# Kernel optimization log

Measured on AMD Instinct MI355X. Metric: run time of the kernel, lower is better.

The kernel has to match this reference:

```python
import math
import jax
import jax.numpy as jnp
from jax import lax

D_MODEL = 1024
BATCH = 1
SEQ = 16384
DEPTH = 4

N_BRANCHES = 4
A_HEADS = 4
A_HEAD_DIM = 64
A_WIDTH = A_HEADS * A_HEAD_DIM
A_CHUNK = 64
B_PAIRS = ((128, 1), (512, 4), (2048, 16))
B_GROUPS = len(B_PAIRS)
B_HEADS = 4
B_HEAD_DIM = 64
B_WIDTH = B_HEADS * B_HEAD_DIM
B_QKV_WIDTH = B_GROUPS * B_WIDTH
C_HEADS = 4
C_HEAD_DIM = 64
C_WIDTH = C_HEADS * C_HEAD_DIM
C_CONV = 5
C_CHUNK = 64
D_Q_HEADS = 8
D_KV_HEADS = 2
D_HEAD_DIM = 64
D_Q_WIDTH = D_Q_HEADS * D_HEAD_DIM
D_KV_WIDTH = D_KV_HEADS * D_HEAD_DIM
D_WINDOW = 128
D_BLOCK = 128
ROPE_THETA = 10000.0
D_FF = 2816
N_EXPERTS = 8
TOP_K = 2
D_FF_EXPERT = 1408
MOE_BLOCK = 128
N_DENSE = (DEPTH + 1) // 2
N_MOE = DEPTH // 2
DEEPNORM_ALPHA = (2 * DEPTH) ** 0.25
DEEPNORM_BETA = (8 * DEPTH) ** -0.25
LN_EPS = 1e-5

IN_SEGMENTS = (
    ('gates', N_BRANCHES * D_MODEL),
    ('a_q', A_WIDTH), ('a_k', A_WIDTH), ('a_v', A_WIDTH), ('a_o', A_WIDTH),
    ('a_if', 2 * 2 * A_HEADS),
    ('b_q', B_QKV_WIDTH), ('b_k', B_QKV_WIDTH), ('b_v', B_QKV_WIDTH),
    ('c_qkv', 3 * C_WIDTH), ('c_gate', C_WIDTH), ('c_beta', 2 * C_HEADS), ('c_decay', 2 * C_HEADS),
    ('d_q', D_Q_WIDTH), ('d_k', D_KV_WIDTH), ('d_v', D_KV_WIDTH),
)
N_IN = sum(size for _, size in IN_SEGMENTS)


F32 = jnp.float32


def split_columns(proj):
    parts = {}
    off = 0
    for name, size in IN_SEGMENTS:
        parts[name] = proj[..., off:off + size]
        off += size
    return parts


def layer_norm(x, w, b):
    xf = x.astype(F32)
    mu = xf.mean(-1, keepdims=True)
    var = jnp.square(xf - mu).mean(-1, keepdims=True)
    return ((xf - mu) * lax.rsqrt(var + LN_EPS) * w.astype(F32) + b.astype(F32)).astype(x.dtype)


def rope_tables(seq_len, dim):
    inv_freq = ROPE_THETA ** (-jnp.arange(0, dim, 2, dtype=F32) / dim)
    ang = jnp.arange(seq_len, dtype=F32)[:, None] * inv_freq[None, :]
    return jnp.cos(ang), jnp.sin(ang)


def apply_rope(t, cos, sin):
    t = t.astype(F32)
    half = t.shape[-1] // 2
    t1, t2 = t[..., :half], t[..., half:]
    c = cos[None, :, None, :]
    s = sin[None, :, None, :]
    return jnp.concatenate([t1 * c - t2 * s, t2 * c + t1 * s], axis=-1)


def banded_attention(q, k, v, half_window, block, sink=None):
    Bn, T, Hq, Dh = q.shape
    Hkv = k.shape[2]
    G = Hq // Hkv
    nb = -(-T // block)
    Tp = nb * block
    pad = Tp - T
    qb = jnp.pad(q.astype(F32), ((0, 0), (0, pad), (0, 0), (0, 0))).reshape(Bn, nb, block, Hkv, G, Dh)
    kp = jnp.pad(k.astype(F32), ((0, 0), (block, pad + block), (0, 0), (0, 0))).reshape(Bn, nb + 2, block, Hkv, Dh)
    vp = jnp.pad(v.astype(F32), ((0, 0), (block, pad + block), (0, 0), (0, 0))).reshape(Bn, nb + 2, block, Hkv, Dh)
    kw = jnp.concatenate([kp[:, :-2], kp[:, 1:-1], kp[:, 2:]], axis=2)
    vw = jnp.concatenate([vp[:, :-2], vp[:, 1:-1], vp[:, 2:]], axis=2)
    qpos = jnp.arange(Tp).reshape(nb, block)
    kpos = (jnp.arange(nb)[:, None] - 1) * block + jnp.arange(3 * block)[None, :]
    valid = ((jnp.abs(qpos[:, :, None] - kpos[:, None, :]) <= half_window)
             & (kpos[:, None, :] >= 0) & (kpos[:, None, :] < T))
    s = jnp.einsum('bnqhgd,bnkhd->bnhgqk', qb, kw) * (Dh ** -0.5)
    s = jnp.where(valid[None, :, None, None], s, -jnp.inf)
    m = s.max(-1)
    if sink is not None:
        sink_b = sink.astype(F32).reshape(Hkv, G)[None, None, :, :, None]
        m = jnp.maximum(m, sink_b)
    p = jnp.exp(s - m[..., None])
    l = p.sum(-1)
    if sink is not None:
        l = l + jnp.exp(sink_b - m)
    acc = jnp.einsum('bnhgqk,bnkhd->bnqhgd', p, vw).reshape(Bn, Tp, Hq, Dh)[:, :T]
    m = m.transpose(0, 1, 4, 2, 3).reshape(Bn, Tp, Hq)[:, :T]
    l = l.transpose(0, 1, 4, 2, 3).reshape(Bn, Tp, Hq)[:, :T]
    return acc, m, l


def dilated_attention(q, k, v, window, dilation):
    Bn, S = q.shape[0], q.shape[1]
    half = window // (2 * dilation)
    sub = S // dilation

    def to_strided(t):
        rest = t.shape[2:]
        return t.reshape((Bn, sub, dilation) + rest).swapaxes(1, 2).reshape((Bn * dilation, sub) + rest)

    def from_strided(t):
        rest = t.shape[2:]
        return t.reshape((Bn, dilation, sub) + rest).swapaxes(1, 2).reshape((Bn, S) + rest)

    acc, m, l = banded_attention(to_strided(q), to_strided(k), to_strided(v), half, half)
    return from_strided(acc), from_strided(m), from_strided(l)


def mlstm_chunkwise(q, k, v, i_pre, log_f):
    Bn, H, S, Dh = q.shape
    L = A_CHUNK
    N = S // L
    q = q.reshape(Bn, H, N, L, Dh)
    k = k.reshape(Bn, H, N, L, Dh)
    v = v.reshape(Bn, H, N, L, Dh)
    ig = i_pre.reshape(Bn, H, N, L)
    b = jnp.cumsum(log_f.reshape(Bn, H, N, L), axis=-1)
    causal = jnp.tril(jnp.ones((L, L), bool))
    d_log = jnp.where(causal, b[..., :, None] - b[..., None, :] + ig[..., None, :], -jnp.inf)
    m_intra = d_log.max(-1)
    w_qk = jnp.exp(d_log - m_intra[..., None]) * jnp.einsum('bhntd,bhnsd->bhnts', q, k)
    intra_num = jnp.einsum('bhnts,bhnsd->bhntd', w_qk, v)
    intra_den = w_qk.sum(-1)
    b_last = b[..., -1]
    s_log = b_last[..., None] - b + ig
    m_chunk = s_log.max(-1)
    s_w = jnp.exp(s_log - m_chunk[..., None])
    c_chunk = jnp.einsum('bhnsd,bhnse->bhnde', k * s_w[..., None], v)
    n_chunk = jnp.einsum('bhns,bhnsd->bhnd', s_w, k)

    def step(carry, inp):
        c, n, m = carry
        bl, mc, cc, nc = inp
        m_new = jnp.maximum(bl + m, mc)
        dec = jnp.exp(bl + m - m_new)
        gain = jnp.exp(mc - m_new)
        c_new = dec[..., None, None] * c + gain[..., None, None] * cc
        n_new = dec[..., None] * n + gain[..., None] * nc
        return (c_new, n_new, m_new), (c, n, m)

    init = (jnp.zeros((Bn, H, Dh, Dh), F32), jnp.zeros((Bn, H, Dh), F32), jnp.zeros((Bn, H), F32))
    xs = (jnp.moveaxis(b_last, 2, 0), jnp.moveaxis(m_chunk, 2, 0),
          jnp.moveaxis(c_chunk, 2, 0), jnp.moveaxis(n_chunk, 2, 0))
    _, (c_prev, n_prev, m_prev) = lax.scan(step, init, xs)
    c_prev = jnp.moveaxis(c_prev, 0, 2)
    n_prev = jnp.moveaxis(n_prev, 0, 2)
    m_prev = jnp.moveaxis(m_prev, 0, 2)
    inter_log = b + m_prev[..., None]
    m_t = jnp.maximum(inter_log, m_intra)
    a_inter = jnp.exp(inter_log - m_t)
    a_intra = jnp.exp(m_intra - m_t)
    num = (a_inter[..., None] * jnp.einsum('bhntd,bhnde->bhnte', q, c_prev)
           + a_intra[..., None] * intra_num)
    den = a_inter * jnp.einsum('bhntd,bhnd->bhnt', q, n_prev) + a_intra * intra_den
    h = num / jnp.maximum(jnp.abs(den), jnp.exp(-m_t))[..., None]
    return h.reshape(Bn, H, S, Dh)


def gated_delta_chunkwise(q, k, v, beta, g):
    Bn, H, S, Dk = q.shape
    Dv = v.shape[-1]
    L = C_CHUNK
    N = S // L
    q = q.reshape(Bn, H, N, L, Dk)
    k = k.reshape(Bn, H, N, L, Dk)
    v = v.reshape(Bn, H, N, L, Dv)
    beta = beta.reshape(Bn, H, N, L)
    gc = jnp.cumsum(g.reshape(Bn, H, N, L), axis=-1)
    incl = jnp.tril(jnp.ones((L, L), bool))
    strict = jnp.tril(jnp.ones((L, L), bool), -1)
    decay = jnp.exp(jnp.where(incl, gc[..., :, None] - gc[..., None, :], -jnp.inf))
    k_beta = k * beta[..., None]
    a_strict = jnp.where(strict, jnp.einsum('bhnid,bhnjd->bhnij', k_beta, k) * decay, 0.0)
    rhs = jnp.concatenate([v * beta[..., None], k_beta * jnp.exp(gc)[..., None]], axis=-1)
    sol = lax.linalg.triangular_solve(a_strict, rhs, left_side=True, lower=True, unit_diagonal=True)
    u, w = sol[..., :Dv], sol[..., Dv:]
    attn = jnp.where(incl, jnp.einsum('bhnid,bhnjd->bhnij', q, k) * decay, 0.0)
    g_last = gc[..., -1]
    k_dec = k * jnp.exp(g_last[..., None] - gc)[..., None]

    def step(state, inp):
        u_n, w_n, kd_n, dl_n = inp
        v_new = u_n - jnp.einsum('bhld,bhde->bhle', w_n, state)
        new_state = dl_n[..., None, None] * state + jnp.einsum('bhld,bhle->bhde', kd_n, v_new)
        return new_state, (state, v_new)

    init = jnp.zeros((Bn, H, Dk, Dv), F32)
    xs = (jnp.moveaxis(u, 2, 0), jnp.moveaxis(w, 2, 0), jnp.moveaxis(k_dec, 2, 0),
          jnp.moveaxis(jnp.exp(g_last), 2, 0))
    _, (s_prev, v_new) = lax.scan(step, init, xs)
    s_prev = jnp.moveaxis(s_prev, 0, 2)
    v_new = jnp.moveaxis(v_new, 0, 2)
    o = (jnp.einsum('bhnld,bhnde->bhnle', q * jnp.exp(gc)[..., None], s_prev)
         + jnp.einsum('bhnij,bhnje->bhnie', attn, v_new))
    return o.reshape(Bn, H, S, Dv)


def flip_seq(t):
    return jnp.flip(t, axis=2)


def mlstm_branch(p, gate_bias, norm_w):
    Bn, S, _ = p['a_q'].shape
    to_heads = lambda t: t.astype(F32).reshape(Bn, S, A_HEADS, A_HEAD_DIM).transpose(0, 2, 1, 3)
    q = to_heads(p['a_q'])
    k = to_heads(p['a_k']) * (A_HEAD_DIM ** -0.5)
    v = to_heads(p['a_v'])
    gp = p['a_if'].astype(F32).reshape(Bn, S, 2, 2, A_HEADS) + gate_bias.astype(F32)
    gp = gp.transpose(2, 3, 0, 4, 1)
# ... rest of the reference not shown
```

## Files before the change

### kernel.hip

```cpp
#include <hip/hip_runtime.h>
#include <hip/hip_cooperative_groups.h>
#include <cstdio>
namespace cg = cooperative_groups;

typedef _Float16 h16;
typedef h16 h8v __attribute__((ext_vector_type(8)));
typedef h16 h4v __attribute__((ext_vector_type(4)));
typedef float f4v __attribute__((ext_vector_type(4)));
typedef float f16v __attribute__((ext_vector_type(16)));
typedef unsigned int u4v __attribute__((ext_vector_type(4)));
#define DI __device__ __forceinline__

constexpr int SEQ = 16384, DM = 1024, NIN = 9248, NSM = 5120;
constexpr int LDH = 72;
constexpr float ALPHA = 1.6817928305074290f;
constexpr int NSLOT = 34816;
constexpr int HALF_LDS = 58368;
constexpr int LDS_BYTES = 147456;
constexpr int MLD = 68;

constexpr size_t OFF_X16 = 0;
constexpr size_t OFF_WSM = OFF_X16 + (size_t)SEQ * DM * 2;
constexpr size_t OFF_WG = OFF_WSM + (size_t)NSM * 1024 * 2;
constexpr size_t OFF_WBR = OFF_WG + (size_t)4096 * 1024 * 2;
// ... 40 lines not shown
};

DI int otid() { int t = threadIdx.x & 255; asm volatile("" : "+v"(t)); return t; }
DI int otid512() { int t = threadIdx.x; asm volatile("" : "+v"(t)); return t; }
DI float sigmoid_(float x) { return 1.f / (1.f + __expf(-x)); }
DI float silu_(float x) { return x / (1.f + __expf(-x)); }
DI float softplus_(float x) { return x > 20.f ? x : log1pf(__expf(x)); }
DI float logsigmoid_(float x) { return fminf(x, 0.f) - log1pf(__expf(-fabsf(x))); }
DI f4v mfma16(h8v a, h8v b, f4v c) { return __builtin_amdgcn_mfma_f32_16x16x32_f16(a, b, c, 0, 0, 0); }
DI f16v mfma32(h8v a, h8v b, f16v c) { return __builtin_amdgcn_mfma_f32_32x32x16_f16(a, b, c, 0, 0, 0); }
DI float wave_incl_sum(float v, int lane) {
#pragma unroll
  for (int o = 1; o < 64; o <<= 1) { float t = __shfl_up(v, o); if (lane >= o) v += t; }
  return v;
}
DI float wave_incl_max(float v, int lane) {
#pragma unroll
  for (int o = 1; o < 64; o <<= 1) { float t = __shfl_up(v, o); if (lane >= o) v = fmaxf(v, t); }
  return v;
}
DI float wave_max(float v) {
#pragma unroll
  for (int o = 32; o >= 1; o >>= 1) v = fmaxf(v, __shfl_xor(v, o));
  return v;
}
DI float wave_sum(float v) {
#pragma unroll
  for (int o = 32; o >= 1; o >>= 1) v += __shfl_xor(v, o);
  return v;
}
DI float grp16_sum(float v) { v += __shfl_xor(v, 1); v += __shfl_xor(v, 2); v += __shfl_xor(v, 4); v += __shfl_xor(v, 8); return v; }
DI float grp16_max(float v) { v = fmaxf(v, __shfl_xor(v, 1)); v = fmaxf(v, __shfl_xor(v, 2)); v = fmaxf(v, __shfl_xor(v, 4)); v = fmaxf(v, __shfl_xor(v, 8)); return v; }

DI void mm64(const h16* A, const h16* B, f4v (&acc)[4], int w, int lane) {
  const int r = lane & 15, q = lane >> 4;
#pragma unroll
  for (int s = 0; s < 2; ++s) {
    h8v a = *(const h8v*)&A[(16 * w + r) * LDH + 32 * s + 8 * q];
#pragma unroll
    for (int nt = 0; nt < 4; ++nt) {
      h8v b = *(const h8v*)&B[(16 * nt + r) * LDH + 32 * s + 8 * q];
      acc[nt] = mfma16(a, b, acc[nt]);
    }
  }
}
DI h8v perm_frag(const h16* img, int row, int s, int q) {
  h4v lo = *(const h4v*)&img[row * LDH + 32 * s + 4 * q];
  h4v hi = *(const h4v*)&img[row * LDH + 32 * s + 16 + 4 * q];
  return __builtin_shufflevector(lo, hi, 0, 1, 2, 3, 4, 5, 6, 7);
}
DI h8v pack8(f4v a, f4v b) {
  h8v r;
  r[0] = (h16)a[0]; r[1] = (h16)a[1]; r[2] = (h16)a[2]; r[3] = (h16)a[3];
  r[4] = (h16)b[0]; r[5] = (h16)b[1]; r[6] = (h16)b[2]; r[7] = (h16)b[3];
  return r;
}
DI void st_h4(h16* p, f4v v) { h4v o; o[0] = (h16)v[0]; o[1] = (h16)v[1]; o[2] = (h16)v[2]; o[3] = (h16)v[3]; *(h4v*)p = o; }

DI void conv_unit(const float* __restrict__ src, int ld, int col0, int k0, h16* __restrict__ dst, int K, int n0, h16* lds) {
  const int t = otid();
  __syncthreads();
  {
    const int c = t & 31, kq = t >> 5;
#pragma unroll
    for (int i = 0; i < 8; ++i) {
      int kk = kq + 8 * i;
      lds[c * LDH + kk] = (h16)src[(size_t)(k0 + kk) * ld + col0 + c];
    }
  }
  __syncthreads();
  {
    const int c = t >> 3, ks = (t & 7) * 8;
    *(u4v*)&dst[(size_t)(n0 + c) * K + k0 + ks] = *(const u4v*)&lds[c * LDH + ks];
  }
}

DI int map_small(int n) {
  if (n < 1024) return 4096 + n;
  if (n < 3328) return 5136 + (n - 1024);
  if (n < 4352) return 7440 + (n - 3328);
  return 8480 + (n - 4352);
}

DI void phase_convert(const Params& p, int l, int bid, int nb, h16* lds) {
  asm volatile("" : "+v"(bid));
  unsigned char* ws = p.ws;
  const float* win = p.w_in + (size_t)l * 1024 * NIN;
  const int jj = l >> 1;
  const bool moe = (l & 1);
  const int nffn = moe ? 8 * 2112 : (2816 + 1408);
  const int total = 2560 + 2048 + 640 + 512 + nffn;
  for (int u = bid; u < total; u += nb) {
    int v = u;
    const float* src; int ld, col0, k0, K, n0; h16* dst;
    if (v < 2560) { n0 = (v >> 4) * 32; k0 = (v & 15) * 64; col0 = map_small(n0); src = win; ld = NIN; K = 1024; dst = (h16*)(ws + OFF_WSM); }
    else if ((v -= 2560) < 2048) { n0 = (v >> 4) * 32; k0 = (v & 15) * 64; col0 = n0; src = win; ld = NIN; K = 1024; dst = (h16*)(ws + OFF_WG); }
    else if ((v -= 2048) < 640) {
      int b, kt;
      if (v < 384) { b = v >> 7; v &= 127; kt = 4; } else { b = 3; v -= 384; kt = 8; }
      n0 = (v / kt) * 32; k0 = (v % kt) * 64; K = kt * 64;
      const float* base = (b == 0) ? p.w_br_a : (b == 1) ? p.w_br_b : (b == 2) ? p.w_br_c : p.w_br_d;
      src = base + (size_t)l * K * 1024; ld = 1024; col0 = n0; dst = (h16*)(ws + OFF_WBR) + (size_t)b * 262144;
    }
    else if ((v -= 640) < 512) { n0 = (v >> 4) * 32; k0 = (v & 15) * 64; col0 = n0; src = p.w_out + (size_t)l * 1024 * 1024; ld = 1024; K = 1024; dst = (h16*)(ws + OFF_WOUT); }
    else {
      v -= 512;
      if (!moe) {
        if (v < 2816) {
          int nbk = v >> 4; k0 = (v & 15) * 64; n0 = nbk * 32; col0 = (nbk >> 1) * 32;
          src = ((nbk & 1) ? p.ffn_w3 : p.ffn_w1) + (size_t)jj * 1024 * 2816; ld = 2816; K = 1024; dst = (h16*)(ws + OFF_WFF);
        } else {
          v -= 2816; n0 = (v / 44) * 32; k0 = (v % 44) * 64; col0 = n0; K = 2816;
          src = p.ffn_w2 + (size_t)jj * 2816 * 1024; ld = 1024; dst = (h16*)(ws + OFF_WFF) + (size_t)5632 * 1024;
        }
      } else {
        int e = v / 2112; v -= e * 2112;
        if (v < 1408) {
          int nbk = v >> 4; k0 = (v & 15) * 64; n0 = nbk * 32; col0 = (nbk >> 1) * 32;
          src = ((nbk & 1) ? p.moe_w3 : p.moe_w1) + (size_t)(jj * 8 + e) * 1024 * 1408; ld = 1408; K = 1024;
          dst = (h16*)(ws + OFF_WFF) + (size_t)e * 2816 * 1024;
        } else {
          v -= 1408; n0 = (v / 22) * 32; k0 = (v % 22) * 64; col0 = n0; K = 1408;
          src = p.moe_w2 + (size_t)(jj * 8 + e) * 1408 * 1024; ld = 1024;
          dst = (h16*)(ws + OFF_WFF) + (size_t)8 * 2816 * 1024 + (size_t)e * 1024 * 1408;
        }
      }
    }
    conv_unit(src, ld, col0, k0, dst, K, n0, lds);
  }
  if (moe) {
    int* cnt = (int*)(ws + MOE_CNT);
    int* st = (int*)(ws + MOE_ST);
    const int gt = bid * 256 + otid(), gs = nb * 256;
    if (gt < 64) cnt[gt] = 0;
    #pragma unroll 1
    for (int i = gt; i < NSLOT; i += gs) st[i] = 0;
  }
}

DI void phase_init(const Params& p, int bid, int nb) {
  asm volatile("" : "+v"(bid));
  float* rc = (float*)(p.ws + OFF_ROPE);
  float* rs = rc + (size_t)SEQ * 32;
  const int gt = bid * 256 + otid(), gs = nb * 256;
  #pragma unroll 1
  for (int i = gt; i < SEQ * 32; i += gs) {
    int pos = i >> 5, d = i & 31;
    float inv = (float)pow(10000.0, -(double)d / 32.0);
    float ang = (float)pos * inv;
    rc[i] = cosf(ang); rs[i] = sinf(ang);
  }
  h16* x16 = (h16*)(p.ws + OFF_X16);
  #pragma unroll 1
  for (int i = gt; i < SEQ * DM / 4; i += gs) {
    float4 v = ((const float4*)p.x)[i];
    h4v o; o[0] = (h16)v.x; o[1] = (h16)v.y; o[2] = (h16)v.z; o[3] = (h16)v.w;
    *(h4v*)&x16[(size_t)i * 4] = o;
  }
}

template <bool GATHER>
DI void gemm_main(const h16* __restrict__ A, int lda, const int* __restrict__ idx, int m0,
                  const h16* __restrict__ B, int ldb, int n0, int K, h16* lds, f16v (&acc)[2][2]) {
  const int tid = otid(), lane = tid & 63, wv = tid >> 6, wm = wv >> 1, wn = wv & 1;
  h16* As = lds; h16* Bs = lds + 128 * LDH;
  const int lr = tid >> 1, lc = (tid & 1) * 32;
  const h16* ap = A + (size_t)(GATHER ? idx[m0 + lr] : (m0 + lr)) * lda + lc;
  const h16* bp = B + (size_t)(n0 + lr) * ldb + lc;
  u4v ra[4], rb[4];
#pragma unroll
  for (int i = 0; i < 4; ++i) { ra[i] = *(const u4v*)(ap + 8 * i); rb[i] = *(const u4v*)(bp + 8 * i); }
  const int nk = K >> 6;
  for (int kt = 0; kt < nk; ++kt) {
    __syncthreads();
#pragma unroll
    for (int i = 0; i < 4; ++i) { *(u4v*)&As[lr * LDH + lc + 8 * i] = ra[i]; *(u4v*)&Bs[lr * LDH + lc + 8 * i] = rb[i]; }
    __syncthreads();
    if (kt + 1 < nk) {
      ap += 64; bp += 64;
#pragma unroll
      for (int i = 0; i < 4; ++i) { ra[i] = *(const u4v*)(ap + 8 * i); rb[i] = *(const u4v*)(bp + 8 * i); }
    }
#pragma unroll
    for (int ks = 0; ks < 4; ++ks) {
      h8v af[2], bf[2];
#pragma unroll
      for (int i = 0; i < 2; ++i) af[i] = *(const h8v*)&As[(wm * 64 + i * 32 + (lane & 31)) * LDH + ks * 16 + 8 * (lane >> 5)];
#pragma unroll
      for (int j = 0; j < 2; ++j) bf[j] = *(const h8v*)&Bs[(wn * 64 + j * 32 + (lane & 31)) * LDH + ks * 16 + 8 * (lane >> 5)];
#pragma unroll
      for (int i = 0; i < 2; ++i)
#pragma unroll
        for (int j = 0; j < 2; ++j) acc[i][j] = mfma32(bf[j], af[i], acc[i][j]);
    }
  }
}
DI void acc_zero(f16v (&acc)[2][2]) {
#pragma unroll
  for (int i = 0; i < 2; ++i)
#pragma unroll
    for (int j = 0; j < 2; ++j)
#pragma unroll
      for (int r = 0; r < 16; ++r) acc[i][j][r] = 0.f;
}
template <class Epi>
DI void gemm_epilogue(f16v (&acc)[2][2], int m0, int n0, Epi epi) {
  const int tid = otid(), lane = tid & 63, wv = tid >> 6, wm = wv >> 1, wn = wv & 1, h = lane >> 5;
#pragma unroll
  for (int i = 0; i < 2; ++i) {
    const int m = m0 + wm * 64 + i * 32 + (lane & 31);
#pragma unroll
    for (int g = 0; g < 4; ++g) {
      const int n = n0 + wn * 64 + 8 * g + 4 * h;
      f4v v0 = {acc[i][0][4 * g], acc[i][0][4 * g + 1], acc[i][0][4 * g + 2], acc[i][0][4 * g + 3]};
      f4v v1 = {acc[i][1][4 * g], acc[i][1][4 * g + 1], acc[i][1][4 * g + 2], acc[i][1][4 * g + 3]};
      epi(m, n, v0, v1);
    }
  }
}


template <bool GATHER>
// ... 79 lines not shown
  const int t = otid(), lane = t & 63, w = t >> 6, r = lane & 15, q = lane >> 4;
  f4v acc[2];
  acc[0] = (f4v){0.f, 0.f, 0.f, 0.f}; acc[1] = (f4v){0.f, 0.f, 0.f, 0.f};
  const int t0 = unit * 64;
  for (int k0 = 0; k0 < 1024; k0 += 64) {
    __syncthreads();
#pragma unroll
    for (int i = 0; i < 4; ++i) { int e = t + 256 * i; int rr = e >> 4, c4 = (e & 15) * 4; *(f4v*)&xt[rr * 68 + c4] = *(const f4v*)&xs[(size_t)(t0 + rr) * DM + k0 + c4]; }
#pragma unroll
    for (int i = 0; i < 8; ++i) { int e = t + 256 * i; int kk = e >> 5, c = e & 31; int col = (c < 16) ? (5120 + c) : (8464 + (c - 16)); wt[kk * 32 + c] = win[(size_t)(k0 + kk) * NIN + col]; }
    __syncthreads();
#pragma unroll
    for (int ks = 0; ks < 16; ++ks) {
      const float a = xt[(16 * w + r) * 68 + ks * 4 + q];
      const float b0 = wt[(ks * 4 + q) * 32 + r], b1 = wt[(ks * 4 + q) * 32 + 16 + r];
      acc[0] = __builtin_amdgcn_mfma_f32_16x16x4f32(a, b0, acc[0], 0, 0, 0);
      acc[1] = __builtin_amdgcn_mfma_f32_16x16x4f32(a, b1, acc[1], 0, 0, 0);
    }
  }
#pragma unroll
  for (int nt = 0; nt < 2; ++nt)
#pragma unroll
    for (int rg = 0; rg < 4; ++rg) ps[(size_t)(t0 + 16 * w + 4 * q + rg) * 32 + 16 * nt + r] = acc[nt][rg];
}

DI void phase_p1(const Params& p, int l, int bid, int nb, int vb, int vnb, unsigned char* smem, unsigned char* smem_half) {
  asm volatile("" : "+v"(vb));
  unsigned char* ws = p.ws;
  const h16* x16 = (const h16*)(ws + OFF_X16);
  const h16* wsm = (const h16*)(ws + OFF_WSM);
  h16* ps = (h16*)(ws + OFF_PS);
  const float* rc = (const float*)(ws + OFF_ROPE);
  const float* rs = rc + (size_t)SEQ * 32;
  for (int u = vb; u < 256; u += vnb) scal_unit(p, l, u, (float*)smem_half);
  for (int u = bid; u < 64 * 20; u += nb) {
    const int m0 = (u / 20) * 256, n0 = (u % 20) * 256;
    f16v acc[4][2]; acc256_zero(acc);
    gemm256_main<false>(x16, DM, nullptr, m0, wsm, 1024, n0, 1024, (h16*)smem, acc);
    gemm256_epilogue(acc, m0, n0, [&](int m, int n, f4v v0, f4v v1) {
      const bool rope = (n >= 1024 && n < 2560) || (n >= 4352 && n < 4992);
      if (rope) {
        const int d = n & 31;
        f4v c = *(const f4v*)&rc[(size_t)m * 32 + d], s = *(const f4v*)&rs[(size_t)m * 32 + d];
        f4v o0 = v0 * c - v1 * s, o1 = v1 * c + v0 * s;
        v0 = o0; v1 = o1;
      }
      st_h4(&ps[(size_t)m * NSM + n], v0);
      st_h4(&ps[(size_t)m * NSM + n + 32], v1);
    });
  }
}

DI void img_store_nat(h16* img, int row, int seg, u4v a, u4v b) {
  *(u4v*)&img[row * LDH + 16 * seg] = a; *(u4v*)&img[row * LDH + 16 * seg + 8] = b;
}
DI void img_store_T(h16* img, int row, int seg, u4v a, u4v b) {
  const h16* pa = (const h16*)&a; const h16* pb = (const h16*)&b;
#pragma unroll
  for (int i = 0; i < 8; ++i) { img[(16 * seg + i) * LDH + row] = pa[i]; img[(16 * seg + 8 + i) * LDH + row] = pb[i]; }
}

template <int NKB>
DI void attn_unit(const Params& p, int l, int mode, int grp, int head, int r0, int dil, int i0, int sub_len, int W, h16* lds) {
  unsigned char* ws = p.ws;
  const h16* P = (const h16*)(ws + OFF_PS);
  h16* Qi = lds; h16* Ki = lds + 64 * LDH; h16* Vt = lds + 128 * LDH; h16* Pi = lds + 192 * LDH;
  const int tid = otid(), lane = tid & 63, w = tid >> 6, r = lane & 15, q = lane >> 4;
  const int lrow = tid >> 2, seg = tid & 3;
  int qcol, kcol, vcol;
  if (mode == 0) { qcol = 1024 + grp * 256 + head * 64; kcol = 1792 + grp * 256 + head * 64; vcol = 2560 + grp * 256 + head * 64; }
  else { qcol = 4352 + head * 64; kcol = 4864 + (head >> 2) * 64; vcol = 4992 + (head >> 2) * 64; }
  __syncthreads();
  {
    const size_t pos = (size_t)r0 + (size_t)dil * (i0 + lrow);
    const h16* g = P + pos * NSM + qcol + 16 * seg;
    img_store_nat(Qi, lrow, seg, *(const u4v*)g, *(const u4v*)(g + 8));
  }
  float mrow[4], lsum[4];
  f4v O[4];
  float m_init = -1e30f, l_init = 0.f;
  if (mode == 1) { m_init = p.d_sink[l * 8 + head]; l_init = 1.f; }
#pragma unroll
  for (int i = 0; i < 4; ++i) { mrow[i] = m_init; lsum[i] = l_init; O[i] = (f4v){0.f, 0.f, 0.f, 0.f}; }
  for (int kb = 0; kb < NKB; ++kb) {
    const int j0 = i0 - W + 64 * kb;
    const bool inr = (j0 >= 0) && (j0 < sub_len);
    const int j0c = inr ? j0 : i0;
    __syncthreads();
    {
      const size_t pos = (size_t)r0 + (size_t)dil * (j0c + lrow);
      const h16* gk = P + pos * NSM + kcol + 16 * seg;
      const h16* gv = P + pos * NSM + vcol + 16 * seg;
      img_store_nat(Ki, lrow, seg, *(const u4v*)gk, *(const u4v*)(gk + 8));
      img_store_T(Vt, lrow, seg, *(const u4v*)gv, *(const u4v*)(gv + 8));
    }
    __syncthreads();
    f4v S[4];
#pragma unroll
    for (int i = 0; i < 4; ++i) S[i] = (f4v){0.f, 0.f, 0.f, 0.f};
    mm64(Qi, Ki, S, w, lane);
    float mx[4], al[4], rsum[4];
    bool vm[4][4];
#pragma unroll
    for (int rg = 0; rg < 4; ++rg) {
      const int row = 16 * w + 4 * q + rg;
      float m_ = -1e30f;
#pragma unroll
      for (int nt = 0; nt < 4; ++nt) {
        const int key = 16 * nt + r;
        const int delta = row - key + W - 64 * kb;
        const bool ok = inr && (delta >= -W) && (delta <= W);
        vm[nt][rg] = ok;
        float s = S[nt][rg] * 0.125f;
        S[nt][rg] = s;
        if (ok) m_ = fmaxf(m_, s);
      }
      mx[rg] = grp16_max(m_);
    }
#pragma unroll
    for (int rg = 0; rg < 4; ++rg) {
      const float mn = fmaxf(mrow[rg], mx[rg]);
      al[rg] = __expf(mrow[rg] - mn);
      mrow[rg] = mn;
      float rs_ = 0.f;
#pragma unroll
      for (int nt = 0; nt < 4; ++nt) {
        float pv = vm[nt][rg] ? __expf(S[nt][rg] - mn) : 0.f;
        rs_ += pv;
        Pi[(16 * w + 4 * q + rg) * LDH + 16 * nt + r] = (h16)pv;
      }
      rsum[rg] = grp16_sum(rs_);
      lsum[rg] = lsum[rg] * al[rg] + rsum[rg];
    }
#pragma unroll
    for (int et = 0; et < 4; ++et)
#pragma unroll
      for (int rg = 0; rg < 4; ++rg) O[et][rg] *= al[rg];
    __syncthreads();
    mm64(Pi, Vt, O, w, lane);
  }
#pragma unroll
  for (int rg = 0; rg < 4; ++rg) {
    const int row = 16 * w + 4 * q + rg;
    const size_t pos = (size_t)r0 + (size_t)dil * (i0 + row);
    const float inv = 1.f / lsum[rg];
    if (mode == 0) {
      h16* ob = (h16*)(ws + OFF_OB) + ((size_t)grp * SEQ + pos) * 256 + head * 64;
#pragma unroll
      for (int et = 0; et < 4; ++et) ob[16 * et + r] = (h16)(O[et][rg] * inv);
      if (r == 0) {
        float* ml = (float*)(ws + OFF_MLB) + (((size_t)grp * SEQ + pos) * 4 + head) * 2;
        ml[0] = mrow[rg]; ml[1] = lsum[rg];
      }
    } else {
      h16* y = (h16*)(ws + OFF_Y) + pos * 1280 + 768 + head * 64;
#pragma unroll
      for (int et = 0; et < 4; ++et) y[16 * et + r] = (h16)(O[et][rg] * inv);
    }
  }
}

DI void bcombine_unit(const Params& p, int unit) {
  unsigned char* ws = p.ws;
  const int gi = unit * 256 + otid();
  const int seg = gi & 7, head = (gi >> 3) & 3, pos = gi >> 5;
  const float* ml = (const float*)(ws + OFF_MLB);
  const h16* ob = (const h16*)(ws + OFF_OB);
  float m[3], lv[3];
#pragma unroll
  for (int g = 0; g < 3; ++g) { const float* q = ml + (((size_t)g * SEQ + pos) * 4 + head) * 2; m[g] = q[0]; lv[g] = q[1]; }
  const float M = fmaxf(m[0], fmaxf(m[1], m[2]));
  float wg[3], den = 0.f;
#pragma unroll
  for (int g = 0; g < 3; ++g) { wg[g] = __expf(m[g] - M) * lv[g]; den += wg[g]; }
  const float inv = 1.f / den;
  float o[8];
#pragma unroll
  for (int i = 0; i < 8; ++i) o[i] = 0.f;
#pragma unroll
// ... 477 lines not shown
    const size_t pos = (size_t)oc * 64 + rr;
    const float g = -__expf(p.c_a_log[l * 8 + dir * 4 + head]) * softplus_(pscal[pos * 32 + 24 + dir * 4 + head] + p.c_dt_bias[l * 8 + dir * 4 + head]);
    gcl[dir * 64 + rr] = wave_incl_sum(g, lane);
  }
  __syncthreads();
  {
    f4v S[4];
#pragma unroll
    for (int i = 0; i < 4; ++i) S[i] = (f4v){0.f, 0.f, 0.f, 0.f};
    mm64(Qi, Ki, S, w, lane);
#pragma unroll
    for (int dir = 0; dir < 2; ++dir) {
#pragma unroll
      for (int nt = 0; nt < 4; ++nt)
#pragma unroll
        for (int rg = 0; rg < 4; ++rg) {
          const int i = 16 * w + 4 * q + rg, j = 16 * nt + r;
          const bool ok = dir ? (j >= i) : (j <= i);
          const float v = ok ? S[nt][rg] * __expf(gcl[dir * 64 + i] - gcl[dir * 64 + j]) : 0.f;
          AT[(dir * 64 + i) * LDH + j] = (h16)v;
        }
      const float eg = __expf(gcl[dir * 64 + lrow]);
#pragma unroll
      for (int i = 0; i < 16; ++i) QG[(dir * 64 + lrow) * LDH + 16 * seg + i] = (h16)((float)Qi[lrow * LDH + 16 * seg + i] * eg);
    }
  }
  __syncthreads();
  f4v o[4];
#pragma unroll
  for (int i = 0; i < 4; ++i) o[i] = (f4v){0.f, 0.f, 0.f, 0.f};
#pragma unroll
  for (int dir = 0; dir < 2; ++dir) {
    const int nloc = dir ? 255 - oc : oc;
    const size_t unit = (size_t)(dir * 4 + head) * 256 + nloc;
    const h16* cs = (const h16*)(ws + OFF_CS) + unit * 4096;
    const h16* cv = (const h16*)(ws + OFF_CVN) + unit * 4096;
#pragma unroll
    for (int s = 0; s < 2; ++s) {
      const h8v Sb = *(const h8v*)&cs[((w * 2 + s) * 64 + lane) * 8];
      const h8v Vb = *(const h8v*)&cv[((w * 2 + s) * 64 + lane) * 8];
#pragma unroll
      for (int it = 0; it < 4; ++it) {
        o[it] = mfma16(perm_frag(QG + dir * 64 * LDH, 16 * it + r, s, q), Sb, o[it]);
        o[it] = mfma16(perm_frag(AT + dir * 64 * LDH, 16 * it + r, s, q), Vb, o[it]);
      }
    }
  }
  __syncthreads();
#pragma unroll
  for (int it = 0; it < 4; ++it)
#pragma unroll
    for (int rg = 0; rg < 4; ++rg) Ol[(16 * it + 4 * q + rg) * 65 + 16 * w + r] = o[it][rg];
  __syncthreads();
  {
    const size_t pos = (size_t)oc * 64 + lrow;
    float v[16]; float ss = 0.f;
#pragma unroll
    for (int i = 0; i < 16; ++i) { v[i] = Ol[lrow * 65 + 16 * seg + i]; ss += v[i] * v[i]; }
    ss += __shfl_xor(ss, 1); ss += __shfl_xor(ss, 2);
    const float rms = rsqrtf(ss * (1.f / 64.f) + 1e-6f);
    const float* nw = p.c_norm_w + l * 64 + 16 * seg;
    const h16* cg_ = P + pos * NSM + 4096 + head * 64 + 16 * seg;
    h8v g0 = *(const h8v*)cg_, g1 = *(const h8v*)(cg_ + 8);
    h8v o0, o1;
#pragma unroll
    for (int i = 0; i < 8; ++i) {
      o0[i] = (h16)(v[i] * rms * nw[i] * silu_((float)g0[i]));
      o1[i] = (h16)(v[8 + i] * rms * nw[8 + i] * silu_((float)g1[i]));
    }
    h16* y = (h16*)(ws + OFF_Y) + pos * 1280 + 512 + head * 64 + 16 * seg;
    *(h8v*)y = o0; *(h8v*)(y + 8) = o1;
  }
}

DI void phase_m1(const Params& p, int l, int bid, int nb, h16* lds) {
  asm volatile("" : "+v"(bid));
  for (int u = bid; u < 2048; u += nb) {
    if (u < 1024) dn_c1_unit(p, l, u & 3, u >> 2, lds);
    else { const int v = u - 1024; mlstm_a1_unit(p, l, v & 3, v >> 2, lds); }
  }
}
DI void phase_m2(const Params& p, int l, int bid, int nb, h16* lds) {
  asm volatile("" : "+v"(bid));
  const int total = 32 + 136 + 2048 + 3072;
  for (int u = bid; u < total; u += nb) {
    int v = u;
    if (v < 32) { dn_c2_unit(p, v >> 2, v & 3); continue; }
    if ((v -= 32) < 136) { mlstm_a2_unit(p, v); continue; }
    if ((v -= 136) < 2048) { attn_unit<5>(p, l, 1, 0, v & 7, 0, 1, (v >> 3) * 64, SEQ, 128, lds); continue; }
    v -= 2048;
    const int grp = v >> 10, x = v & 1023, head = x & 3, tl = x >> 2;
    const int dil = (grp == 0) ? 1 : (grp == 1) ? 4 : 16;
    const int sub = SEQ / dil, tps = sub >> 6;
    const int res = tl / tps, ti = tl % tps;
    attn_unit<3>(p, l, 0, grp, head, res, dil, ti * 64, sub, 64, lds);
  }
}
DI void phase_m3(const Params& p, int l, int bid, int nb, h16* lds) {
  asm volatile("" : "+v"(bid));
  const int total = 1024 + 1024 + 2048;
  for (int u = bid; u < total; u += nb) {
    int v = u;
    if (v < 1024) { mlstm_a3_unit(p, l, v & 3, v >> 2, lds); continue; }
    if ((v -= 1024) < 1024) { dn_c3_unit(p, l, v & 3, v >> 2, lds); continue; }
    bcombine_unit(p, v - 1024);
  }
}

DI void phase_gates(const Params& p, int bid, int nb, h16* lds) {
  unsigned char* ws = p.ws;
  const h16* x16 = (const h16*)(ws + OFF_X16);
  const h16* wg = (const h16*)(ws + OFF_WG);
  h16* G = (h16*)(ws + OFF_GATES);
  for (int u = bid; u < 64 * 16; u += nb) {
    const int m0 = (u >> 4) * 256, n0 = (u & 15) * 256;
    f16v acc[4][2]; acc256_zero(acc);
    gemm256_main<false>(x16, DM, nullptr, m0, wg, 1024, n0, 1024, lds, acc);
    gemm256_epilogue(acc, m0, n0, [&](int m, int n, f4v v0, f4v v1) {
      f4v a, b;
#pragma unroll
      for (int i = 0; i < 4; ++i) { a[i] = sigmoid_(v0[i]); b[i] = sigmoid_(v1[i]); }
      st_h4(&G[(size_t)m * 4096 + n], a); st_h4(&G[(size_t)m * 4096 + n + 32], b);
    });
  }
}
DI void phase_merge(const Params& p, int bid, int nb, h16* lds) {
  asm volatile("" : "+v"(bid));
  unsigned char* ws = p.ws;
  const h16* Y = (const h16*)(ws + OFF_Y);
  const h16* wbr = (const h16*)(ws + OFF_WBR);
  const h16* G = (const h16*)(ws + OFF_GATES);
  h16* Mg = (h16*)(ws + OFF_MERGED);
  for (int u = bid; u < 128 * 8; u += nb) {
    const int m0 = (u >> 3) * 128, n0 = (u & 7) * 128;
    f16v macc[2][2]; acc_zero(macc);
#pragma unroll 1
    for (int b = 0; b < 4; ++b) {
      const int Kb = (b == 3) ? 512 : 256;
      f16v acc[2][2]; acc_zero(acc);
      gemm_main<false>(Y + b * 256, 1280, nullptr, m0, wbr + (size_t)b * 262144, Kb, n0, Kb, lds, acc);
      const int tid = otid(), lane = tid & 63, wv = tid >> 6, wm = wv >> 1, wn = wv & 1, h = lane >> 5;
#pragma unroll
      for (int i = 0; i < 2; ++i) {
        const int m = m0 + wm * 64 + i * 32 + (lane & 31);
#pragma unroll
        for (int g = 0; g < 4; ++g) {
          const int n = n0 + wn * 64 + 8 * g + 4 * h;
          const h4v g0 = *(const h4v*)&G[(size_t)m * 4096 + b * 1024 + n];
          const h4v g1 = *(const h4v*)&G[(size_t)m * 4096 + b * 1024 + n + 32];
#pragma unroll
          for (int e = 0; e < 4; ++e) {
            macc[i][0][4 * g + e] += (float)g0[e] * acc[i][0][4 * g + e];
            macc[i][1][4 * g + e] += (float)g1[e] * acc[i][1][4 * g + e];
          }
        }
      }
    }
    gemm_epilogue(macc, m0, n0, [&](int m, int n, f4v v0, f4v v1) {
      st_h4(&Mg[(size_t)m * DM + n], v0); st_h4(&Mg[(size_t)m * DM + n + 32], v1);
    });
  }
}
DI void phase_resid_gemm(const Params& p, const h16* A, int lda, const h16* W, int K, const float* xres, int bid, int nb, h16* lds) {
  float* out = p.out;
  for (int u = bid; u < 64 * 4; u += nb) {
    const int m0 = (u >> 2) * 256, n0 = (u & 3) * 256;
    f16v acc[4][2]; acc256_zero(acc);
    gemm256_main<false>(A, lda, nullptr, m0, W, K, n0, K, lds, acc);
    gemm256_epilogue(acc, m0, n0, [&](int m, int n, f4v v0, f4v v1) {
// ... 170 lines not shown
  }
}


#define XB_TMO      128
#define XB_XCNT(j)  (256  + 64 * (j))
#define XB_XSUB(j)  (1280 + 64 * (j))
#define XB_XGEN(j)  (2304 + 64 * (j))
#define XB_TOP      3328
#define XB_TOPGEN   3392
#define XCD_BAR_WORDS 3456
#define XB_SPIN_CAP (1u << 22)
#define LAS __attribute__((address_space(3)))
DI unsigned xb_ld(unsigned* p) { return __hip_atomic_load(p, __ATOMIC_RELAXED, __HIP_MEMORY_SCOPE_AGENT); }
DI unsigned xb_add(unsigned* p, unsigned v) { return __hip_atomic_fetch_add(p, v, __ATOMIC_RELAXED, __HIP_MEMORY_SCOPE_AGENT); }
DI unsigned xb_xcc_id() { return (unsigned)__builtin_amdgcn_s_getreg((3 << 11) | 20) & 0xFu; }
#define XB_SPIN(cond, bar) do { unsigned _sp = 0; while (cond) { __builtin_amdgcn_s_sleep(1); \
    if ((++_sp & 255u) == 0u) { if (xb_ld(&(bar)[XB_TMO])) break; if (_sp > XB_SPIN_CAP) { atomicAdd(&(bar)[XB_TMO], 1u); break; } } } } while (0)
struct XcdBarrier { unsigned* bar; unsigned x; volatile LAS unsigned* st; };
DI XcdBarrier xcd_barrier_post(unsigned* bar, volatile LAS unsigned* st) {
  XcdBarrier b; b.bar = bar; b.x = xb_xcc_id(); b.st = st;
  if (threadIdx.x == 0) (void)xb_add(&bar[XB_XCNT(b.x)], 1u);
  return b;
}
DI void xcd_barrier_complete(unsigned* bar, unsigned x, unsigned& nloc, unsigned& nx) {
  const unsigned G = gridDim.x * gridDim.y * gridDim.z;
  unsigned sum, cnt, mine, sp = 0u;
  for (;;) {
    sum = 0u; cnt = 0u; mine = 0u;
#pragma unroll
    for (unsigned j = 0; j < 16; ++j) { const unsigned c = xb_ld(&bar[XB_XCNT(j)]); sum += c; cnt += (c > 0u) ? 1u : 0u; mine = (j == x) ? c : mine; }
    if (sum == G) break;
    __builtin_amdgcn_s_sleep(1);
    if ((++sp & 255u) == 0u) { if (xb_ld(&bar[XB_TMO])) break; if (sp > XB_SPIN_CAP) { atomicAdd(&bar[XB_TMO], 1u); break; } }
  }
  nloc = mine > 0u ? mine : 1u; nx = cnt > 0u ? cnt : 1u;
}
DI void xcd_barrier(const XcdBarrier& b) {
  asm volatile("s_waitcnt vmcnt(0)" ::: "memory");
  __syncthreads();
  if (threadIdx.x == 0) {
    unsigned* bar = b.bar;
    __builtin_amdgcn_s_waitcnt(0);
    unsigned nloc = b.st[0], nx = b.st[1];
    if (nloc == 0u) { xcd_barrier_complete(bar, b.x, nloc, nx); b.st[0] = nloc; b.st[1] = nx; }
    const unsigned old = xb_add(&bar[XB_XSUB(b.x)], 1u);
    const unsigned gen = old / nloc;
    if (old + 1u == (gen + 1u) * nloc) {
      __builtin_amdgcn_fence(__ATOMIC_RELEASE, "agent");
      asm volatile("s_waitcnt vmcnt(0)" ::: "memory");
      const unsigned og = xb_add(&bar[XB_TOP], 1u);
      const unsigned tg = og / nx;
      if (og + 1u == (tg + 1u) * nx) xb_add(&bar[XB_TOPGEN], 1u);
      else XB_SPIN(xb_ld(&bar[XB_TOPGEN]) == tg, bar);
      __builtin_amdgcn_fence(__ATOMIC_ACQUIRE, "agent");
      xb_add(&bar[XB_XGEN(b.x)], 1u);
      asm volatile("s_waitcnt vmcnt(0)" ::: "memory");
    } else {
      XB_SPIN(xb_ld(&bar[XB_XGEN(b.x)]) == gen, bar);
      __builtin_amdgcn_fence(__ATOMIC_ACQUIRE, "agent");
      asm volatile("s_waitcnt vmcnt(0)" ::: "memory");
    }
  }
  __syncthreads();
}

extern __shared__ __attribute__((aligned(16))) unsigned char smem_dyn[];
__global__ void __launch_bounds__(512) fwd_megakernel(Params p) {
  cg::grid_group grid = cg::this_grid();
  unsigned char* smem = smem_dyn;
  const int half = threadIdx.x >> 8;
  unsigned char* smem_half = smem_dyn + half * HALF_LDS;
  h16* lds = (h16*)smem;
  h16* ldh = (h16*)smem_half;
  const int bid = blockIdx.x, nb = gridDim.x;
  const int vb = bid * 2 + half, vnb = nb * 2;
  unsigned char* ws = p.ws;
  __shared__ u4v xb_words;
  if (threadIdx.x == 0) xb_words = (u4v){0u, 0u, 0u, 0u};
  __syncthreads();
  XcdBarrier xb = xcd_barrier_post((unsigned*)(ws + OFF_BAR), (volatile LAS unsigned*)&xb_words);

  phase_init(p, vb, vnb);
  phase_convert(p, 0, vb, vnb, ldh);
  grid.sync();
  for (int l = 0; l < 4; ++l) {
    phase_p1(p, l, bid, nb, vb, vnb, smem, smem_half);
    xcd_barrier(xb);
    phase_m1(p, l, vb, vnb, ldh);
    xcd_barrier(xb);
    phase_m2(p, l, vb, vnb, ldh);
    xcd_barrier(xb);
    phase_m3(p, l, vb, vnb, ldh);
    xcd_barrier(xb);
    phase_gates(p, bid, nb, lds);
    xcd_barrier(xb);
    phase_merge(p, vb, vnb, ldh);
    xcd_barrier(xb);
    phase_resid_gemm(p, (const h16*)(ws + OFF_MERGED), DM, (const h16*)(ws + OFF_WOUT), 1024, (l == 0) ? p.x : p.out, bid, nb, lds);
    xcd_barrier(xb);
    phase_ln(p, l, 1, vb, vnb);
    xcd_barrier(xb);
    if (l & 1) {
      phase_assign(p, vb, vnb);
      xcd_barrier(xb);
      phase_ffn1_moe(p, bid, nb, lds);
      xcd_barrier(xb);
      phase_ffn2_moe(p, bid, nb, lds);
      xcd_barrier(xb);
    } else {
      phase_ffn1_dense(p, bid, nb, lds);
      xcd_barrier(xb);
      phase_resid_gemm(p, (const h16*)(ws + OFF_H), 2816, (const h16*)(ws + OFF_WFF) + (size_t)5632 * 1024, 2816, p.out, bid, nb, lds);
      xcd_barrier(xb);
    }
    phase_ln(p, l, 2, vb, vnb);
    if (l + 1 < 4) { phase_convert(p, l + 1, vb, vnb, ldh); xcd_barrier(xb); }
  }
}

extern "C" void kernel_launch(void* const* d_in, const int* in_sizes, int n_in, void* d_out, int out_size, void* d_ws, size_t ws_size, hipStream_t stream) {
  static int grid_blocks = 0;
  if (!grid_blocks) {
    int dev = 0, cus = 0, per_cu = 0;
    hipGetDevice(&dev);
    hipDeviceGetAttribute(&cus, hipDeviceAttributeMultiprocessorCount, dev);
    hipFuncSetAttribute((const void*)fwd_megakernel, hipFuncAttributeMaxDynamicSharedMemorySize, LDS_BYTES);
    hipOccupancyMaxActiveBlocksPerMultiprocessor(&per_cu, fwd_megakernel, 512, LDS_BYTES);
    if (per_cu > 1) per_cu = 1;
    if (per_cu < 1) per_cu = 1;
    grid_blocks = cus * per_cu;
    if (ws_size < WS_END) fprintf(stderr, "workspace too small: %zu < %zu\n", ws_size, (size_t)WS_END);
  }
  Params p{};
  const float* const* in = (const float* const*)d_in;
  p.x = in[0]; p.w_in = in[1]; p.a_gate_bias = in[2]; p.a_norm_w = in[3]; p.c_conv_w = in[4]; p.c_a_log = in[5]; p.c_dt_bias = in[6];
  p.c_norm_w = in[7]; p.d_sink = in[8]; p.w_br_a = in[9]; p.w_br_b = in[10]; p.w_br_c = in[11]; p.w_br_d = in[12]; p.w_out = in[13];
  p.ln1_w = in[14]; p.ln1_b = in[15]; p.ln2_w = in[16]; p.ln2_b = in[17]; p.ffn_w1 = in[18]; p.ffn_w3 = in[19]; p.ffn_w2 = in[20];
  p.moe_router = in[21]; p.moe_w1 = in[22]; p.moe_w3 = in[23]; p.moe_w2 = in[24];
  p.out = (float*)d_out; p.ws = (unsigned char*)d_ws;
  void* args[] = {&p};
  hipMemsetAsync((unsigned char*)d_ws + OFF_BAR, 0, XCD_BAR_WORDS * 4, stream);
  hipError_t e = hipLaunchCooperativeKernel((void*)fwd_megakernel, dim3(grid_blocks), dim3(512), args, LDS_BYTES, stream);
  if (e != hipSuccess) fprintf(stderr, "cooperative launch failed: %s (grid %d)\n", hipGetErrorString(e), grid_blocks);
}
```

Measured before the change: 8.192 ms.

## Overlap weight conversion with attention phase and prefetch K/V tiles

The separate weight-conversion phase at the end of each layer is split up. Its units now go into the phase_m2 work queue, alongside the attention and recurrence units. Current-layer non-projection weights and next-layer projection weights are converted there, and the MoE counter reset moves into that phase too. This removes one idle-prone barrier-separated phase, at the cost of a longer, mixed m2 queue. Separately, the attention loop register-prefetches the next K/V block from global memory while computing on the current one, hiding load latency at the cost of extra registers.

```diff
diff --git a/kernel.hip b/kernel.hip
--- a/kernel.hip
+++ b/kernel.hip
@@ -146,62 +146,63 @@
   return 8480 + (n - 4352);
 }
 
-DI void phase_convert(const Params& p, int l, int bid, int nb, h16* lds) {
-  asm volatile("" : "+v"(bid));
+DI int conv_total(int l) { return 2560 + 2048 + 640 + 512 + ((l & 1) ? 8 * 2112 : (2816 + 1408)); }
+DI void conv_one(const Params& p, int l, int u, h16* lds) {
   unsigned char* ws = p.ws;
   const float* win = p.w_in + (size_t)l * 1024 * NIN;
   const int jj = l >> 1;
   const bool moe = (l & 1);
-  const int nffn = moe ? 8 * 2112 : (2816 + 1408);
-  const int total = 2560 + 2048 + 640 + 512 + nffn;
-  for (int u = bid; u < total; u += nb) {
     int v = u;
-    const float* src; int ld, col0, k0, K, n0; h16* dst;
-    if (v < 2560) { n0 = (v >> 4) * 32; k0 = (v & 15) * 64; col0 = map_small(n0); src = win; ld = NIN; K = 1024; dst = (h16*)(ws + OFF_WSM); }
-    else if ((v -= 2560) < 2048) { n0 = (v >> 4) * 32; k0 = (v & 15) * 64; col0 = n0; src = win; ld = NIN; K = 1024; dst = (h16*)(ws + OFF_WG); }
-    else if ((v -= 2048) < 640) {
-      int b, kt;
-      if (v < 384) { b = v >> 7; v &= 127; kt = 4; } else { b = 3; v -= 384; kt = 8; }
-      n0 = (v / kt) * 32; k0 = (v % kt) * 64; K = kt * 64;
-      const float* base = (b == 0) ? p.w_br_a : (b == 1) ? p.w_br_b : (b == 2) ? p.w_br_c : p.w_br_d;
-      src = base + (size_t)l * K * 1024; ld = 1024; col0 = n0; dst = (h16*)(ws + OFF_WBR) + (size_t)b * 262144;
-    }
-    else if ((v -= 640) < 512) { n0 = (v >> 4) * 32; k0 = (v & 15) * 64; col0 = n0; src = p.w_out + (size_t)l * 1024 * 1024; ld = 1024; K = 1024; dst = (h16*)(ws + OFF_WOUT); }
-    else {
-      v -= 512;
-      if (!moe) {
-        if (v < 2816) {
-          int nbk = v >> 4; k0 = (v & 15) * 64; n0 = nbk * 32; col0 = (nbk >> 1) * 32;
-          src = ((nbk & 1) ? p.ffn_w3 : p.ffn_w1) + (size_t)jj * 1024 * 2816; ld = 2816; K = 1024; dst = (h16*)(ws + OFF_WFF);
-        } else {
-          v -= 2816; n0 = (v / 44) * 32; k0 = (v % 44) * 64; col0 = n0; K = 2816;
-          src = p.ffn_w2 + (size_t)jj * 2816 * 1024; ld = 1024; dst = (h16*)(ws + OFF_WFF) + (size_t)5632 * 1024;
-        }
-      } else {
-        int e = v / 2112; v -= e * 2112;
-        if (v < 1408) {
-          int nbk = v >> 4; k0 = (v & 15) * 64; n0 = nbk * 32; col0 = (nbk >> 1) * 32;
-          src = ((nbk & 1) ? p.moe_w3 : p.moe_w1) + (size_t)(jj * 8 + e) * 1024 * 1408; ld = 1408; K = 1024;
-          dst = (h16*)(ws + OFF_WFF) + (size_t)e * 2816 * 1024;
-        } else {
-          v -= 1408; n0 = (v / 22) * 32; k0 = (v % 22) * 64; col0 = n0; K = 1408;
-          src = p.moe_w2 + (size_t)(jj * 8 + e) * 1408 * 1024; ld = 1024;
-          dst = (h16*)(ws + OFF_WFF) + (size_t)8 * 2816 * 1024 + (size_t)e * 1024 * 1408;
-        }
-      }
-    }
-    conv_unit(src, ld, col0, k0, dst, K, n0, lds);
-  }
-  if (moe) {
-    int* cnt = (int*)(ws + MOE_CNT);
-    int* st = (int*)(ws + MOE_ST);
-    const int gt = bid * 256 + otid(), gs = nb * 256;
-    if (gt < 64) cnt[gt] = 0;
-    #pragma unroll 1
-    for (int i = gt; i < NSLOT; i += gs) st[i] = 0;
-  }
-}
-
+const float* src; int ld, col0, k0, K, n0; h16* dst;
+if (v < 2560) { n0 = (v >> 4) * 32; k0 = (v & 15) * 64; col0 = map_small(n0); src = win; ld = NIN; K = 1024; dst = (h16*)(ws + OFF_WSM); }
+else if ((v -= 2560) < 2048) { n0 = (v >> 4) * 32; k0 = (v & 15) * 64; col0 = n0; src = win; ld = NIN; K = 1024; dst = (h16*)(ws + OFF_WG); }
+else if ((v -= 2048) < 640) {
+  int b, kt;
+  if (v < 384) { b = v >> 7; v &= 127; kt = 4; } else { b = 3; v -= 384; kt = 8; }
+  n0 = (v / kt) * 32; k0 = (v % kt) * 64; K = kt * 64;
+  const float* base = (b == 0) ? p.w_br_a : (b == 1) ? p.w_br_b : (b == 2) ? p.w_br_c : p.w_br_d;
+  src = base + (size_t)l * K * 1024; ld = 1024; col0 = n0; dst = (h16*)(ws + OFF_WBR) + (size_t)b * 262144;
+}
+else if ((v -= 640) < 512) { n0 = (v >> 4) * 32; k0 = (v & 15) * 64; col0 = n0; src = p.w_out + (size_t)l * 1024 * 1024; ld = 1024; K = 1024; dst = (h16*)(ws + OFF_WOUT); }
+else {
+  v -= 512;
+  if (!moe) {
+    if (v < 2816) {
+      int nbk = v >> 4; k0 = (v & 15) * 64; n0 = nbk * 32; col0 = (nbk >> 1) * 32;
+      src = ((nbk & 1) ? p.ffn_w3 : p.ffn_w1) + (size_t)jj * 1024 * 2816; ld = 2816; K = 1024; dst = (h16*)(ws + OFF_WFF);
+    } else {
+      v -= 2816; n0 = (v / 44) * 32; k0 = (v % 44) * 64; col0 = n0; K = 2816;
+      src = p.ffn_w2 + (size_t)jj * 2816 * 1024; ld = 1024; dst = (h16*)(ws + OFF_WFF) + (size_t)5632 * 1024;
+    }
+  } else {
+    int e = v / 2112; v -= e * 2112;
+    if (v < 1408) {
+      int nbk = v >> 4; k0 = (v & 15) * 64; n0 = nbk * 32; col0 = (nbk >> 1) * 32;
+      src = ((nbk & 1) ? p.moe_w3 : p.moe_w1) + (size_t)(jj * 8 + e) * 1024 * 1408; ld = 1408; K = 1024;
+      dst = (h16*)(ws + OFF_WFF) + (size_t)e * 2816 * 1024;
+    } else {
+      v -= 1408; n0 = (v / 22) * 32; k0 = (v % 22) * 64; col0 = n0; K = 1408;
+      src = p.moe_w2 + (size_t)(jj * 8 + e) * 1408 * 1024; ld = 1024;
+      dst = (h16*)(ws + OFF_WFF) + (size_t)8 * 2816 * 1024 + (size_t)e * 1024 * 1408;
+    }
+  }
+}
+conv_unit(src, ld, col0, k0, dst, K, n0, lds);
+}
+DI void phase_convert_range(const Params& p, int l, int ubegin, int uend, int bid, int nb, h16* lds) {
+  asm volatile("" : "+v"(bid));
+  for (int u = ubegin + bid; u < uend; u += nb) conv_one(p, l, u, lds);
+}
+DI void moe_reset(const Params& p, int bid, int nb) {
+  unsigned char* ws = p.ws;
+  int* cnt = (int*)(ws + MOE_CNT);
+  int* st = (int*)(ws + MOE_ST);
+  int gs = nb * 256; asm volatile("" : "+s"(gs));
+  const int gt = bid * 256 + otid();
+  if (gt < 64) cnt[gt] = 0;
+#pragma unroll 1
+  for (int i = gt; i < NSLOT; i += gs) st[i] = 0;
+}
 DI void phase_init(const Params& p, int bid, int nb) {
   asm volatile("" : "+v"(bid));
   float* rc = (float*)(p.ws + OFF_ROPE);
@@ -447,19 +448,20 @@
   if (mode == 1) { m_init = p.d_sink[l * 8 + head]; l_init = 1.f; }
 #pragma unroll
   for (int i = 0; i < 4; ++i) { mrow[i] = m_init; lsum[i] = l_init; O[i] = (f4v){0.f, 0.f, 0.f, 0.f}; }
+  u4v pk0, pk1, pv0, pv1;
+#define ATT_PREFETCH(kb_) do { const int j0p_ = i0 - W + 64 * (kb_); const int j0q_ = ((j0p_ >= 0) && (j0p_ < sub_len)) ? j0p_ : i0; \
+    const size_t posp_ = (size_t)r0 + (size_t)dil * (j0q_ + lrow);                                                                  \
+    const h16* gk_ = P + posp_ * NSM + kcol + 16 * seg; const h16* gv_ = P + posp_ * NSM + vcol + 16 * seg;                           \
+    pk0 = *(const u4v*)gk_; pk1 = *(const u4v*)(gk_ + 8); pv0 = *(const u4v*)gv_; pv1 = *(const u4v*)(gv_ + 8); } while (0)
+  ATT_PREFETCH(0);
   for (int kb = 0; kb < NKB; ++kb) {
     const int j0 = i0 - W + 64 * kb;
     const bool inr = (j0 >= 0) && (j0 < sub_len);
-    const int j0c = inr ? j0 : i0;
     __syncthreads();
-    {
-      const size_t pos = (size_t)r0 + (size_t)dil * (j0c + lrow);
-      const h16* gk = P + pos * NSM + kcol + 16 * seg;
-      const h16* gv = P + pos * NSM + vcol + 16 * seg;
-      img_store_nat(Ki, lrow, seg, *(const u4v*)gk, *(const u4v*)(gk + 8));
-      img_store_T(Vt, lrow, seg, *(const u4v*)gv, *(const u4v*)(gv + 8));
-    }
+    img_store_nat(Ki, lrow, seg, pk0, pk1);
+    img_store_T(Vt, lrow, seg, pv0, pv1);
     __syncthreads();
+    if (kb + 1 < NKB) ATT_PREFETCH(kb + 1);
     f4v S[4];
 #pragma unroll
     for (int i = 0; i < 4; ++i) S[i] = (f4v){0.f, 0.f, 0.f, 0.f};
@@ -1103,9 +1105,15 @@
 }
 DI void phase_m2(const Params& p, int l, int bid, int nb, h16* lds) {
   asm volatile("" : "+v"(bid));
-  const int total = 32 + 136 + 2048 + 3072;
-  for (int u = bid; u < total; u += nb) {
+  const int nA = conv_total(l) - 2560;
+  const int nB = (l + 1 < 4) ? 2560 : 0;
+  const int total = 32 + 136 + 2048 + 3072 + nA + nB;
+  if (l & 1) moe_reset(p, bid, nb);
+  const int ustart = (bid < 32) ? bid : bid;
+  const int ustep = (bid < 32) ? total : (nb - 32);
+  for (int u = ustart; u < total; u += ustep) {
     int v = u;
+    if (v >= 5288) { v -= 5288; if (v < nA) conv_one(p, l, 2560 + v, lds); else conv_one(p, l + 1, v - nA, lds); continue; }
     if (v < 32) { dn_c2_unit(p, v >> 2, v & 3); continue; }
     if ((v -= 32) < 136) { mlstm_a2_unit(p, v); continue; }
     if ((v -= 136) < 2048) { attn_unit<5>(p, l, 1, 0, v & 7, 0, 1, (v >> 3) * 64, SEQ, 128, lds); continue; }
@@ -1442,7 +1450,7 @@
   XcdBarrier xb = xcd_barrier_post((unsigned*)(ws + OFF_BAR), (volatile LAS unsigned*)&xb_words);
 
   phase_init(p, vb, vnb);
-  phase_convert(p, 0, vb, vnb, ldh);
+  phase_convert_range(p, 0, 0, 2560, vb, vnb, ldh);
   grid.sync();
   for (int l = 0; l < 4; ++l) {
     phase_p1(p, l, bid, nb, vb, vnb, smem, smem_half);
@@ -1475,7 +1483,7 @@
       xcd_barrier(xb);
     }
     phase_ln(p, l, 2, vb, vnb);
-    if (l + 1 < 4) { phase_convert(p, l + 1, vb, vnb, ldh); xcd_barrier(xb); }
+    if (l + 1 < 4) xcd_barrier(xb);
   }
 }
 
```

Result: faster. 7.722 ms (-5.7%).
